# Performance work log

Hardware: AMD Instinct MI355X
Metric: run time of the kernel (lower is better)

The kernel has to match this reference:

```python
import jax
import jax.numpy as jnp
from jax import lax

D_MODEL = 1024
BATCH = 8
SEQ = 2048
DEPTH = 1

GRID_W = 64
CTX_LEN = 256
POOL_GROUPS = 4
POOL_WINDOWS = (2, 4, 8, 16)
POOL_WIDTH = D_MODEL // 2
POOL_GROUP_DIM = POOL_WIDTH // POOL_GROUPS
RET_HEADS = 8
RET_QK_DIM = D_MODEL // 16
RET_V_DIM = D_MODEL // 8
RET_QK_WIDTH = RET_HEADS * RET_QK_DIM
RET_V_WIDTH = RET_HEADS * RET_V_DIM
RET_CHUNK = 128
K_SCALE = RET_QK_DIM ** -0.5
ROPE_BASE = 10000.0
D_FF = ((8 * D_MODEL + 3 * 256 - 1) // (3 * 256)) * 256
EPS = 1e-6

P_OFF = 0
Q_OFF = P_OFF + POOL_WIDTH
K_OFF = Q_OFF + RET_QK_WIDTH
V_OFF = K_OFF + RET_QK_WIDTH
G_OFF = V_OFF + RET_V_WIDTH
GA_OFF = G_OFF + RET_V_WIDTH
GB_OFF = GA_OFF + D_MODEL
IN_WIDTH = GB_OFF + D_MODEL


def rms_norm(x, gain):
    xf = x.astype(jnp.float32)
    y = xf * lax.rsqrt(jnp.mean(xf * xf, axis=-1, keepdims=True) + EPS)
    return (y * gain.astype(jnp.float32)).astype(x.dtype)


def modulate(h, shift, scale):
    return h * (1.0 + scale) + shift


def swiglu(h, w1, w3, w2):
    return (jax.nn.silu(h @ w1) * (h @ w3)) @ w2


def centred_box_mean(u, window, axis):
    n = u.shape[axis]
    cs = jnp.cumsum(u.astype(jnp.float32), axis=axis)
    pad = [(0, 0)] * u.ndim
    pad[axis] = (1, 0)
    cs = jnp.pad(cs, pad)
    pos = jnp.arange(n)
    lo = jnp.clip(pos - window // 2, 0, n)
    hi = jnp.clip(pos + (window - window // 2), 0, n)
    total = jnp.take(cs, hi, axis=axis) - jnp.take(cs, lo, axis=axis)
    shape = [1] * u.ndim
    shape[axis] = n
    count = (hi - lo).astype(jnp.float32).reshape(shape)
    return (total / count).astype(u.dtype)


def pool_mixer(u, rows, w_pool, pool_scale):
    B, L, _ = u.shape
    groups = jnp.split(u, POOL_GROUPS, axis=-1)
    diffs = []
    for g, w in enumerate(POOL_WINDOWS):
        ug = groups[g]
        if rows is None:
            m = centred_box_mean(ug, w, 1)
        else:
            grid = ug.reshape(B, rows, GRID_W, POOL_GROUP_DIM)
            m = centred_box_mean(centred_box_mean(grid, w, 2), w, 1).reshape(B, L, POOL_GROUP_DIM)
        diffs.append(m - ug)
    d = jnp.stack(diffs, axis=2)
    y = jnp.einsum('blgc,gcd->blgd', d, w_pool)
    return y.reshape(B, L, POOL_WIDTH) * pool_scale


def rope_2d(length, dtype):
    t = jnp.arange(length)
    row = (t // GRID_W).astype(jnp.float32)
    col = (t % GRID_W).astype(jnp.float32)
    n_freq = RET_QK_DIM // 4
    inv_freq = ROPE_BASE ** (-jnp.arange(n_freq, dtype=jnp.float32) / n_freq)
    ang = jnp.concatenate([row[:, None] * inv_freq, col[:, None] * inv_freq], axis=-1)
    return jnp.cos(ang).astype(dtype), jnp.sin(ang).astype(dtype)


def apply_rope(t, cos, sin):
    half = t.shape[-1] // 2
    t1, t2 = t[..., :half], t[..., half:]
    cos = cos[None, :, None, :]
    sin = sin[None, :, None, :]
    return jnp.concatenate([t1 * cos - t2 * sin, t1 * sin + t2 * cos], axis=-1)


def chunk_retention(q, k, v, log_gamma, s0, include_diag):
    B, L, H, _ = q.shape
    Dv = v.shape[-1]
    C = RET_CHUNK
    n = L // C
    lg = log_gamma.astype(jnp.float32)
    idx = jnp.arange(C, dtype=jnp.float32)
    diff = idx[:, None] - idx[None, :]
    keep = (diff >= 0) if include_diag else (diff > 0)
    intra = jnp.where(keep[None], jnp.exp(lg[:, None, None] * jnp.maximum(diff, 0.0)[None]), 0.0).astype(q.dtype)
    q_dec = jnp.exp(lg[:, None] * (idx + 1.0)).astype(q.dtype)
    k_dec = jnp.exp(lg[:, None] * (C - 1.0 - idx)).astype(q.dtype)
    c_dec = jnp.exp(lg * C).astype(q.dtype)

    def to_chunks(t):
        return t.reshape(B, n, C, H, t.shape[-1]).transpose(1, 0, 3, 2, 4)

    def step(state, chunk):
        qi, ki, vi = chunk
        scores = jnp.einsum('bhqd,bhkd->bhqk', qi, ki) * intra[None]
        out = (jnp.einsum('bhqk,bhkv->bhqv', scores, vi)
               + jnp.einsum('bhqd,bhdv->bhqv', qi * q_dec[None, :, :, None], state))
        state = (state * c_dec[None, :, None, None]
                 + jnp.einsum('bhkd,bhkv->bhdv', ki * k_dec[None, :, :, None], vi))
        return state, out

    _, out = lax.scan(step, s0, (to_chunks(q), to_chunks(k), to_chunks(v)))
    return out.transpose(1, 0, 3, 2, 4).reshape(B, L, H, Dv)


def bidir_retention(q, k, v, lg_f, lg_b, s_f, s_b):
    y_f = chunk_retention(q, k, v, lg_f, s_f, True)
    y_b = chunk_retention(jnp.flip(q, 1), jnp.flip(k, 1), jnp.flip(v, 1), lg_b, s_b, False)
    return y_f + jnp.flip(y_b, 1)


def context_final_states(k, v, lg_f, lg_b):
    Lc = k.shape[1]
    pos = jnp.arange(Lc, dtype=jnp.float32)
    w_f = jnp.exp(lg_f.astype(jnp.float32)[:, None] * (Lc - 1.0 - pos)).astype(k.dtype)
    w_b = jnp.exp(lg_b.astype(jnp.float32)[:, None] * pos).astype(k.dtype)
    s_f = jnp.einsum('hl,blhd,blhv->bhdv', w_f, k, v)
    s_b = jnp.einsum('hl,blhd,blhv->bhdv', w_b, k, v)
    return s_f, s_b


def head_group_norm(y, gain):
    B, L, H, Dv = y.shape
    yf = y.astype(jnp.float32)
    mu = jnp.mean(yf, axis=-1, keepdims=True)
    var = jnp.mean(jnp.square(yf - mu), axis=-1, keepdims=True)
    yn = ((yf - mu) * lax.rsqrt(var + EPS)).reshape(B, L, H * Dv)
    return (yn * gain.astype(jnp.float32)).astype(y.dtype)


def token_mixers(z, rows, rope, s_f, s_b, lg_f, lg_b, w_pool, pool_scale, gn_w, w_pa, w_rb, w_o):
    B, L, _ = z.shape
    u = z[..., P_OFF:Q_OFF]
    q = z[..., Q_OFF:K_OFF].reshape(B, L, RET_HEADS, RET_QK_DIM)
    k = z[..., K_OFF:V_OFF].reshape(B, L, RET_HEADS, RET_QK_DIM) * K_SCALE
    v = z[..., V_OFF:G_OFF].reshape(B, L, RET_HEADS, RET_V_DIM)
    g = z[..., G_OFF:GA_OFF]
    gate_a = jax.nn.sigmoid(z[..., GA_OFF:GB_OFF])
    gate_b = jax.nn.sigmoid(z[..., GB_OFF:IN_WIDTH])
    branch_a = pool_mixer(u, rows, w_pool, pool_scale) @ w_pa
    if rope is not None:
        q = apply_rope(q, rope[0], rope[1])
        k = apply_rope(k, rope[0], rope[1])
    y = bidir_retention(q, k, v, lg_f, lg_b, s_f, s_b)
    y = head_group_norm(y, gn_w) * jax.nn.silu(g)
    branch_b = y @ w_rb
    return (gate_a * branch_a + gate_b * branch_b) @ w_o


def setup_inputs(seed: int = 0) -> dict:
    key = jax.random.key(seed)
    ks = jax.random.split(key, 21)

    def nrm(k, shape, scale):
        return jax.random.normal(k, shape, jnp.float32) * scale

    decay_logit = jnp.log(2.0 ** (5.0 + jnp.arange(RET_HEADS, dtype=jnp.float32)) - 1.0)
    return {
        'x': nrm(ks[0], (BATCH, SEQ, D_MODEL), 1.0),
        'c': nrm(ks[1], (BATCH, D_MODEL), 1.0),
        'ctx': nrm(ks[2], (BATCH, CTX_LEN, D_MODEL), 1.0),
        'c_ctx': nrm(ks[3], (D_MODEL,), 1.0),
        'w_ada': nrm(ks[4], (DEPTH, D_MODEL, 6 * D_MODEL), 0.5 * D_MODEL ** -0.5),
        'b_ada': nrm(ks[5], (DEPTH, 6 * D_MODEL), 0.01),
        'norm_mix': 1.0 + nrm(ks[6], (DEPTH, D_MODEL), 0.05),
        'norm_ffn': 1.0 + nrm(ks[7], (DEPTH, D_MODEL), 0.05),
        'w_in': nrm(ks[8], (DEPTH, D_MODEL, IN_WIDTH), D_MODEL ** -0.5),
        'w_pool': nrm(ks[9], (DEPTH, POOL_GROUPS, POOL_GROUP_DIM, POOL_GROUP_DIM), POOL_GROUP_DIM ** -0.5),
        'pool_scale': 1.0 + nrm(ks[10], (DEPTH, POOL_WIDTH), 0.1),
        'ret_decay_f': decay_logit + nrm(ks[11], (DEPTH, RET_HEADS), 0.1),
        'ret_decay_b': decay_logit + nrm(ks[12], (DEPTH, RET_HEADS), 0.1),
        'ret_gn_w': 1.0 + nrm(ks[13], (DEPTH, RET_V_WIDTH), 0.05),
        'w_pa': nrm(ks[14], (DEPTH, POOL_WIDTH, D_MODEL), POOL_WIDTH ** -0.5),
        'w_rb': nrm(ks[15], (DEPTH, RET_V_WIDTH, D_MODEL), RET_V_WIDTH ** -0.5),
        'w_o': nrm(ks[16], (DEPTH, D_MODEL, D_MODEL), D_MODEL ** -0.5),
        'w_ff1': nrm(ks[17], (DEPTH, D_MODEL, D_FF), D_MODEL ** -0.5),
        'w_ff3': nrm(ks[18], (DEPTH, D_MODEL, D_FF), D_MODEL ** -0.5),
        'w_ff2': nrm(ks[19], (DEPTH, D_FF, D_MODEL), D_FF ** -0.5),
        'norm_final': 1.0 + nrm(ks[20], (D_MODEL,), 0.05),
    }


def reference(x, c, ctx, c_ctx, w_ada, b_ada, norm_mix, norm_ffn, w_in, w_pool, pool_scale,
              ret_decay_f, ret_decay_b, ret_gn_w, w_pa, w_rb, w_o, w_ff1, w_ff3, w_ff2, norm_final):
    B, L, _ = x.shape
    rows = L // GRID_W
    rope = rope_2d(L, x.dtype)
    silu_c = jax.nn.silu(c)
    silu_cc = jax.nn.silu(c_ctx)
    for l in range(DEPTH):
        update_ctx = l < DEPTH - 1
        mod = silu_c @ w_ada[l] + b_ada[l]
        sh_m, sc_m, g_m, sh_f, sc_f, g_f = [m[:, None, :] for m in jnp.split(mod, 6, axis=-1)]
        mod_c = silu_cc @ w_ada[l] + b_ada[l]
        shc_m, scc_m, gc_m, shc_f, scc_f, gc_f = jnp.split(mod_c, 6, axis=-1)
        lg_f = jax.nn.log_sigmoid(ret_decay_f[l])
        lg_b = jax.nn.log_sigmoid(ret_decay_b[l])
        mixer_params = (lg_f, lg_b, w_pool[l], pool_scale[l], ret_gn_w[l], w_pa[l], w_rb[l], w_o[l])

        hc = modulate(rms_norm(ctx, norm_mix[l]), shc_m, scc_m)
        if update_ctx:
            zc = hc @ w_in[l]
            kc_raw, vc_raw = zc[..., K_OFF:V_OFF], zc[..., V_OFF:G_OFF]
        else:
            kvc = hc @ w_in[l][:, K_OFF:G_OFF]
            kc_raw, vc_raw = kvc[..., :RET_QK_WIDTH], kvc[..., RET_QK_WIDTH:]
        Lc = ctx.shape[1]
        kc = kc_raw.reshape(B, Lc, RET_HEADS, RET_QK_DIM) * K_SCALE
        vc = vc_raw.reshape(B, Lc, RET_HEADS, RET_V_DIM)
        s_f, s_b = context_final_states(kc, vc, lg_f, lg_b)

        h = modulate(rms_norm(x, norm_mix[l]), sh_m, sc_m)
        x = x + g_m * token_mixers(h @ w_in[l], rows, rope, s_f, s_b, *mixer_params)
        h = modulate(rms_norm(x, norm_ffn[l]), sh_f, sc_f)
        x = x + g_f * swiglu(h, w_ff1[l], w_ff3[l], w_ff2[l])

        if update_ctx:
            zero_state = jnp.zeros((B, RET_HEADS, RET_QK_DIM, RET_V_DIM), ctx.dtype)
            ctx = ctx + gc_m * token_mixers(zc, None, None, zero_state, zero_state, *mixer_params)
            hc = modulate(rms_norm(ctx, norm_ffn[l]), shc_f, scc_f)
            ctx = ctx + gc_f * swiglu(hc, w_ff1[l], w_ff3[l], w_ff2[l])
    return rms_norm(x, norm_final)
```

## Files before the change

kernel.hip:

```cpp
#include <hip/hip_runtime.h>
#include <hip/hip_cooperative_groups.h>
#include <cstdio>
#include <cstdint>
namespace cg = cooperative_groups;

#ifndef MK_PER_PHASE
#define MK_PER_PHASE 0
#endif

namespace pg8 {
#define PG8_LAS __attribute__((address_space(3)))
typedef unsigned short bf16_t;
typedef short bf16x8 __attribute__((ext_vector_type(8)));
typedef float f32x4 __attribute__((ext_vector_type(4)));
typedef unsigned u32x4 __attribute__((ext_vector_type(4)));
constexpr int BM = 256, BK = 64, HALF = 128, HTB = HALF * BK * 2  , STAGE_BYTES = 8 * HTB, NXCD = 8, WGM = 8;

__host__ __device__ __forceinline__ int lds_byte(int r, int c) { const int st = (r >> 4) * 2 + (c >> 5), rr = r & 15, cc = c & 31, ob = rr * 64 + cc * 2; return st * 1024 + (ob ^ (((ob >> 9) & 1) << 5)); }
__host__ __device__ __forceinline__ void stage_rc(int b, int& R, int& C) { const int st = b / 1024, sb = b % 1024, swz = sb ^ (((sb >> 9) & 1) << 5); R = (st >> 1) * 16 + swz / 64; C = (st & 1) * 32 + (swz % 64) / 2; }
__host__ __device__ __forceinline__ int perm32(int rho) { const int n = rho >> 4, i = rho & 15; return 8 * (i >> 2) + 4 * n + (i & 3); }

struct Unit { int pm, pn, g; };
struct Gemm { const bf16_t* A; const bf16_t* Bt; const bf16_t* A2; const bf16_t* Bt2; int K;
    __device__ __forceinline__ const char* abase(const Unit& u) const { return (const char*)(u.g ? A2 : A) + (size_t)u.pm * (size_t)(2 * HALF) * K * 2; }
// ... 319 lines not shown
        for (int b = 0; b < 9; ++b) acc[b] += __int_as_float(__builtin_amdgcn_readlane(__float_as_int(sv[b]), kk)) * wv[kk]; }
#pragma unroll
    for (int b = 0; b < 9; ++b) MODP[((size_t)kc * 9 + b) * MODW + col] = acc[b];
}

template <int U> __device__ __forceinline__ void norm_rows_bf16(const float* src0, bf16* dst0, int r, int rend, int rstride, const f32x4 (&gs)[4], const f32x4 (&sh)[4], int lane) {
    for (; r < rend; r += U * rstride) {
        f32x4 v[U][4];
#pragma unroll
        for (int u = 0; u < U; ++u) if (r + u * rstride < rend) {
#pragma unroll
            for (int j = 0; j < 4; ++j) v[u][j] = *(const f32x4*)(src0 + (size_t)(r + u * rstride) * DM + 4 * lane + 256 * j); }
#pragma unroll
        for (int u = 0; u < U; ++u) if (r + u * rstride < rend) {
            float ss = 0.f;
#pragma unroll
            for (int j = 0; j < 4; ++j) ss += (v[u][j].x * v[u][j].x + v[u][j].y * v[u][j].y) + (v[u][j].z * v[u][j].z + v[u][j].w * v[u][j].w);
            const float rstd = rsqrtf(wave_sum(ss) * (1.f / DM) + EPS);
            bf16* dst = dst0 + (size_t)(r + u * rstride) * DM;
#pragma unroll
            for (int j = 0; j < 4; ++j) { const f32x4 o = v[u][j] * rstd * gs[j] + sh[j]; u32x2 w; w.x = pk2(o.x, o.y); w.y = pk2(o.z, o.w); *(u32x2*)(dst + 4 * lane + 256 * j) = w; } }
    }
}
__device__ __forceinline__ void p1_norm(LAS unsigned char* lds, const float* __restrict__ x, const float* __restrict__ ctx, const float* __restrict__ gain, const float* __restrict__ b_ada, const float* MODP,
                                         bf16* H, bf16* HC, int bx, int G, int tid, int wave, int lane) {
    LAS float* tab = (LAS float*)lds;
    const int total = MT + MCX, per = (total + G - 1) / G, r1 = ((bx + 1) * per < total) ? (bx + 1) * per : total;
    int r = bx * per;
    while (r < r1) {
        const int b = (r < MT) ? (r >> 11) : 8, bend = (b < 8) ? (b + 1) * SL : total, rend = (r1 < bend) ? r1 : bend;
        {   const int col = 2 * tid; f32x2_t s = *(const f32x2_t*)(b_ada + col), c = *(const f32x2_t*)(b_ada + DM + col);
#pragma unroll
            for (int kc = 0; kc < NKC; ++kc) { s += *(const f32x2_t*)(MODP + ((size_t)kc * 9 + b) * MODW + col); c += *(const f32x2_t*)(MODP + ((size_t)kc * 9 + b) * MODW + DM + col); }
            const f32x2_t g = *(const f32x2_t*)(gain + col);
            tab[col] = g.x * (1.f + c.x); tab[col + 1] = g.y * (1.f + c.y); tab[DM + col] = s.x; tab[DM + col + 1] = s.y; }
        __syncthreads();
        f32x4 gs[4], sh[4];
#pragma unroll
        for (int j = 0; j < 4; ++j) { gs[j] = *(const LAS f32x4*)(tab + 4 * lane + 256 * j); sh[j] = *(const LAS f32x4*)(tab + DM + 4 * lane + 256 * j); }
        if (b < 8) norm_rows_bf16<3>(x, H, r + wave, rend, NWAVES, gs, sh, lane);
        else norm_rows_bf16<3>(ctx - (size_t)MT * DM, HC - (size_t)MT * DM, r + wave, rend, NWAVES, gs, sh, lane);
        __syncthreads();
        r = rend;
    }
}
__device__ __forceinline__ void p8_norm(const float* x1, const float* __restrict__ gain, const float* MOD, bf16* H2, int bx, int G, int wave, int lane) {
    const int per = (MT + G - 1) / G, r1 = ((bx + 1) * per < MT) ? (bx + 1) * per : MT;
    int r = bx * per;
    while (r < r1) {
        const int b = r >> 11, bend = (b + 1) * SL, rend = (r1 < bend) ? r1 : bend;
        f32x4 gs[4], sh[4];
#pragma unroll
        for (int j = 0; j < 4; ++j) { const int col = 4 * lane + 256 * j;
            const f32x4 s = *(const f32x4*)(MOD + (size_t)b * MODW + 3 * DM + col), c = *(const f32x4*)(MOD + (size_t)b * MODW + 4 * DM + col), g = *(const f32x4*)(gain + col);
            sh[j] = s; gs[j] = g * (c + 1.0f); }
        norm_rows_bf16<4>(x1, H2, r + wave, rend, NWAVES, gs, sh, lane);
        r = rend;
    }
}
__device__ __forceinline__ void p11_norm(float* out, const float* __restrict__ gain, int gw, int NGW, int lane) {
    f32x4 g[4];
#pragma unroll
    for (int j = 0; j < 4; ++j) g[j] = *(const f32x4*)(gain + 4 * lane + 256 * j);
    constexpr int U = 4;
    for (int r = gw; r < MT; r += U * NGW) {
        f32x4 v[U][4];
#pragma unroll
        for (int u = 0; u < U; ++u) if (r + u * NGW < MT) {
#pragma unroll
            for (int j = 0; j < 4; ++j) v[u][j] = *(const f32x4*)(out + (size_t)(r + u * NGW) * DM + 4 * lane + 256 * j); }
#pragma unroll
        for (int u = 0; u < U; ++u) if (r + u * NGW < MT) {
            float ss = 0.f;
#pragma unroll
            for (int j = 0; j < 4; ++j) ss += (v[u][j].x * v[u][j].x + v[u][j].y * v[u][j].y) + (v[u][j].z * v[u][j].z + v[u][j].w * v[u][j].w);
            const float rstd = rsqrtf(wave_sum(ss) * (1.f / DM) + EPS);
            float* p = out + (size_t)(r + u * NGW) * DM;
#pragma unroll
            for (int j = 0; j < 4; ++j) *(f32x4*)(p + 4 * lane + 256 * j) = v[u][j] * rstd * g[j]; }
    }
}

__device__ __forceinline__ int vt_off(int v, int j) { return v * 272 + ((((j >> 3) ^ (v >> 3)) & 15) << 4) + (j & 7) * 2; }
__device__ __forceinline__ void stage_vt(LAS unsigned char* vt, const bf16* vbase, int ld, int tid) {
    const int vseg = tid & 15, j0 = (tid >> 4) * 4;
    u32x4 r[4];
#pragma unroll
    for (int jj = 0; jj < 4; ++jj) r[jj] = *(const u32x4*)(vbase + (size_t)(j0 + jj) * ld + vseg * 8);
#pragma unroll
    for (int e2 = 0; e2 < 4; ++e2) {
        const unsigned a0 = r[0][e2], a1 = r[1][e2], a2 = r[2][e2], a3 = r[3][e2];
        u32x2 lo, hi; lo.x = (a0 & 0xffffu) | (a1 << 16); lo.y = (a2 & 0xffffu) | (a3 << 16); hi.x = (a0 >> 16) | (a1 & 0xffff0000u); hi.y = (a2 >> 16) | (a3 & 0xffff0000u);
        const int v = vseg * 8 + 2 * e2;
        *(LAS u32x2*)(vt + vt_off(v, j0)) = lo; *(LAS u32x2*)(vt + vt_off(v + 1, j0)) = hi;
    }
}
__device__ __forceinline__ void rope_cs(int tok, int f, float& cs, float& sn) {
    const float pos = (float)((f < 16) ? (tok >> 6) : (tok & 63));
    const float ang = pos * ex2(-(float)(f & 15) * 0.8304820237218406f);
    cs = __cosf(ang); sn = __sinf(ang);
}
__device__ __forceinline__ void a_item(LAS unsigned char* lds, const bf16* Z, const bf16* ZC, bf16* AT, float lgf2, float lgb2, int b, int h, int pos, int tid, int wave, int lane) {
    LAS unsigned char* Vt = lds; LAS unsigned char* Kt = lds + 34816;
    const bool lat = pos >= 2; const int c = pos - 2;
    const bf16* kbase = lat ? Z + ((size_t)b * SL + c * 128) * INW + K_OFF + h * DK : ZC + ((size_t)b * LCX + pos * 128) * 1536 + h * DK;
    const bf16* vbase = lat ? Z + ((size_t)b * SL + c * 128) * INW + V_OFF + h * DV : ZC + ((size_t)b * LCX + pos * 128) * 1536 + 512 + h * DV;
    const int ld = lat ? INW : 1536;
    stage_vt(Vt, vbase, ld, tid);
    if (tid < 256) {
        const int tt = tid & 127, dir = tid >> 7, ds = tt & 3, j0 = (tt >> 2) * 4, d0 = ds * 8;
        const float lg2 = dir ? lgb2 : lgf2;
        unsigned p1[8][2], p2[8][2];
#pragma unroll
        for (int jp = 0; jp < 2; ++jp) {
            float o1[2][8], o2[2][8];
#pragma unroll
            for (int q = 0; q < 2; ++q) { const int j = j0 + 2 * jp + q;
                float x1[8], x2[8]; unpack8(*(const u32x4*)(kbase + (size_t)j * ld + d0), x1); unpack8(*(const u32x4*)(kbase + (size_t)j * ld + 32 + d0), x2);
                const float dec = ex2(lg2 * (float)(dir ? j : 127 - j)) * 0.125f;
#pragma unroll
                for (int e = 0; e < 8; ++e) {
                    float a = x1[e], bb = x2[e];
                    if (lat) { float cs, sn; rope_cs(c * 128 + j, d0 + e, cs, sn); const float t1 = a * cs - bb * sn, t2 = a * sn + bb * cs; a = t1; bb = t2; }
                    o1[q][e] = a * dec; o2[q][e] = bb * dec; } }
#pragma unroll
            for (int e = 0; e < 8; ++e) { p1[e][jp] = pk2(o1[0][e], o1[1][e]); p2[e][jp] = pk2(o2[0][e], o2[1][e]); }
        }
#pragma unroll
        for (int e = 0; e < 8; ++e) { u32x2 w1, w2; w1.x = p1[e][0]; w1.y = p1[e][1]; w2.x = p2[e][0]; w2.y = p2[e][1];
            *(LAS u32x2*)(Kt + vt_off(dir * 64 + d0 + e, j0)) = w1; *(LAS u32x2*)(Kt + vt_off(dir * 64 + 32 + d0 + e, j0)) = w2; }
    }
    __syncthreads();
    const int fr = lane & 15, fq = lane >> 4;
    f32x4 acc[8];
#pragma unroll
    for (int ct = 0; ct < 8; ++ct) acc[ct] = (f32x4){0.f, 0.f, 0.f, 0.f};
#pragma unroll
    for (int ks = 0; ks < 4; ++ks) {
        const bf16x8 a = *(const LAS bf16x8*)(Vt + vt_off(16 * wave + fr, 32 * ks + 8 * fq));
#pragma unroll
        for (int ct = 0; ct < 8; ++ct) { const bf16x8 bb = *(const LAS bf16x8*)(Kt + vt_off(16 * ct + fr, 32 * ks + 8 * fq)); acc[ct] = __builtin_amdgcn_mfma_f32_16x16x32_bf16(a, bb, acc[ct], 0, 0, 0); }
    }
    bf16* ob = AT + ((size_t)((b * NH + h) * NPOS + pos)) * 16384;
#pragma unroll
    for (int ct = 0; ct < 8; ++ct)
#pragma unroll
        for (int r = 0; r < 4; ++r) ob[(16 * wave + 4 * fq + r) * 128 + 16 * ct + fr] = f2bf(acc[ct][r]);
    __syncthreads();
}
__device__ __forceinline__ void pool_item(LAS unsigned char* lds, const bf16* Z, bf16* Db, int b, int g, int r, int chh, int tid) {
    LAS float* cs = (LAS float*)lds;
    const int c = tid >> 3, sg = tid & 7, ch0 = g * 128 + chh * 64 + sg * 8, hw = 1 << g;
    const int rlo = (r - hw > 0) ? r - hw : 0, rhi = (r + hw < 32) ? r + hw : 32, clo = (c - hw > 0) ? c - hw : 0, chi = (c + hw < 64) ? c + hw : 64;
    float sum[8], own[8];
#pragma unroll
    for (int e = 0; e < 8; ++e) { sum[e] = 0.f; own[e] = 0.f; }
    for (int rr = rlo; rr < rhi; ++rr) {
        float x[8]; unpack8(*(const u32x4*)(Z + ((size_t)b * SL + rr * 64 + c) * INW + ch0), x);
#pragma unroll
        for (int e = 0; e < 8; ++e) { sum[e] += x[e]; if (rr == r) own[e] = x[e]; }
    }
    *(LAS f32x4*)(cs + c * 68 + sg * 8) = (f32x4){sum[0], sum[1], sum[2], sum[3]}; *(LAS f32x4*)(cs + c * 68 + sg * 8 + 4) = (f32x4){sum[4], sum[5], sum[6], sum[7]};
    __syncthreads();
    f32x4 h0 = (f32x4){0.f, 0.f, 0.f, 0.f}, h1 = h0;
    for (int cc = clo; cc < chi; ++cc) { h0 += *(const LAS f32x4*)(cs + cc * 68 + sg * 8); h1 += *(const LAS f32x4*)(cs + cc * 68 + sg * 8 + 4); }
    const float inv = 1.f / (float)((rhi - rlo) * (chi - clo));
    float o[8];
#pragma unroll
    for (int e = 0; e < 4; ++e) { o[e] = h0[e] * inv - own[e]; o[4 + e] = h1[e] * inv - own[4 + e]; }
    *(u32x4*)(Db + ((size_t)b * SL + r * 64 + c) * PWD + ch0) = pack8(o);
    __syncthreads();
}
__device__ __forceinline__ void scan_item(const bf16* AT, bf16* ST, float lgf2, float lgb2, int bh, int q, int tid) {
    const int e0 = q * 4096 + tid * 8; const bool dirb = ((tid & 15) >= 8);
    const float cd = ex2((dirb ? lgb2 : lgf2) * 128.f);
    const bf16* ab = AT + (size_t)bh * NPOS * 16384 + e0; bf16* sb = ST + (size_t)bh * NCH * 16384 + e0;
    float S[8];
#pragma unroll
    for (int e = 0; e < 8; ++e) S[e] = 0.f;
#pragma unroll
    for (int s = 0; s < NPOS; ++s) {
        if (s >= 2) { const int cc = dirb ? 17 - s : s - 2; *(u32x4*)(sb + (size_t)cc * 16384) = pack8(S); }
        if (s < NPOS - 1) { const int posr = dirb ? (s < 2 ? 1 - s : 19 - s) : s; float a[8]; unpack8(*(const u32x4*)(ab + (size_t)posr * 16384), a);
#pragma unroll
            for (int e = 0; e < 8; ++e) S[e] = cd * S[e] + a[e]; }
    }
}
#define WG_BARRIER() do { asm volatile("s_waitcnt lgkmcnt(0)" ::: "memory"); __builtin_amdgcn_s_barrier(); asm volatile("" ::: "memory"); } while (0)
struct R3Pre { u32x4 q1, q2, k1, k2, v[4]; };
__device__ __forceinline__ void r3_load(R3Pre& p, const bf16* Z, const bf16* ST, int it, int tid, int wave, int lane) {
    const int bh = it >> 4, c = it & 15, b = bh >> 3, h = bh & 7; const size_t grow0 = (size_t)b * SL + c * 128;
    {   const bf16* zr = Z + (grow0 + (tid >> 2)) * INW + h * DK + (tid & 3) * 8;
        p.q1 = *(const u32x4*)(zr + Q_OFF); p.q2 = *(const u32x4*)(zr + Q_OFF + 32); p.k1 = *(const u32x4*)(zr + K_OFF); p.k2 = *(const u32x4*)(zr + K_OFF + 32); }
    {   const bf16* vb = Z + (grow0 + (tid >> 4) * 4) * INW + V_OFF + h * DV + (tid & 15) * 8;
#pragma unroll
        for (int jj = 0; jj < 4; ++jj) p.v[jj] = *(const u32x4*)(vb + (size_t)jj * INW); }
}
__device__ __forceinline__ void vt_write(LAS unsigned char* vt, const u32x4 (&r)[4], int tid) {
    const int vseg = tid & 15, j0 = (tid >> 4) * 4;
#pragma unroll
    for (int e2 = 0; e2 < 4; ++e2) {
        const unsigned a0 = r[0][e2], a1 = r[1][e2], a2 = r[2][e2], a3 = r[3][e2];
        u32x2 lo, hi; lo.x = (a0 & 0xffffu) | (a1 << 16); lo.y = (a2 & 0xffffu) | (a3 << 16); hi.x = (a0 >> 16) | (a1 & 0xffff0000u); hi.y = (a2 >> 16) | (a3 & 0xffff0000u);
        const int v = vseg * 8 + 2 * e2;
        *(LAS u32x2*)(vt + vt_off(v, j0)) = lo; *(LAS u32x2*)(vt + vt_off(v + 1, j0)) = hi;
    }
}
__device__ __forceinline__ void r3_item(LAS unsigned char* lds, R3Pre& pre, const bf16* Z, const bf16* ST, bf16* YN, const float* __restrict__ gnw, const float* __restrict__ dec_f, const float* __restrict__ dec_b,
                                         int it, int nxt, int tid, int wave, int lane) {
    asm volatile("" : "+v"(tid), "+v"(lane));
    LAS unsigned char* Qs = lds; LAS unsigned char* Ks = lds + 18432; LAS unsigned char* Vt = lds + 36864; LAS unsigned char* Ps = lds + 71680; LAS unsigned char* Ss = lds + 106496;
    const int bh = it >> 4, c = it & 15, b = bh >> 3, h = bh & 7;
    const float lgf2 = log2_sigmoid(dec_f[h]), lgb2 = log2_sigmoid(dec_b[h]);
    const size_t grow0 = (size_t)b * SL + c * 128;
    u32x4 stv[4], gcur[4];
    {   const bf16* sp = ST + ((size_t)(bh * NCH + c)) * 16384;
#pragma unroll
        for (int i = 0; i < 4; ++i) { const int idx = tid + NTHR * i; stv[i] = *(const u32x4*)(sp + (idx >> 4) * 128 + (idx & 15) * 8); } }
#pragma unroll
    for (int i = 0; i < 4; ++i) { const int idx = lane + 64 * i; gcur[i] = *(const u32x4*)(Z + (grow0 + 16 * wave + (idx >> 4)) * INW + G_OFF + h * DV + (idx & 15) * 8); }
    {
        const int row = tid >> 2, d0 = (tid & 3) * 8, tok = c * 128 + row;
        float q1[8], q2[8], k1[8], k2[8];
        unpack8(pre.q1, q1); unpack8(pre.q2, q2); unpack8(pre.k1, k1); unpack8(pre.k2, k2);
        float qa[8], qb[8], ka[8], kb[8];
#pragma unroll
        for (int e = 0; e < 8; ++e) { float cs, sn; rope_cs(tok, d0 + e, cs, sn);
            qa[e] = q1[e] * cs - q2[e] * sn; qb[e] = q1[e] * sn + q2[e] * cs;
            ka[e] = (k1[e] * cs - k2[e] * sn) * 0.125f; kb[e] = (k1[e] * sn + k2[e] * cs) * 0.125f; }
        *(LAS u32x4*)(Qs + row * 144 + d0 * 2) = pack8(qa); *(LAS u32x4*)(Qs + row * 144 + (32 + d0) * 2) = pack8(qb);
        *(LAS u32x4*)(Ks + row * 144 + d0 * 2) = pack8(ka); *(LAS u32x4*)(Ks + row * 144 + (32 + d0) * 2) = pack8(kb);
    }
    vt_write(Vt, pre.v, tid);
#pragma unroll
    for (int i = 0; i < 4; ++i) { const int idx = tid + NTHR * i; *(LAS u32x4*)(Ss + (idx >> 4) * 272 + (idx & 15) * 16) = stv[i]; }
    if (nxt >= 0) r3_load(pre, Z, ST, nxt, tid, wave, lane);
    WG_BARRIER();
    const int fr = lane & 15, fq = lane >> 4, i0 = 16 * wave;
    f32x4 s[8];
#pragma unroll
    for (int ct = 0; ct < 8; ++ct) s[ct] = (f32x4){0.f, 0.f, 0.f, 0.f};
#pragma unroll
    for (int ks = 0; ks < 2; ++ks) {
        const bf16x8 a = *(const LAS bf16x8*)(Qs + (i0 + fr) * 144 + (32 * ks + 8 * fq) * 2);
#pragma unroll
        for (int ct = 0; ct < 8; ++ct) { const bf16x8 bb = *(const LAS bf16x8*)(Ks + (16 * ct + fr) * 144 + (32 * ks + 8 * fq) * 2); s[ct] = __builtin_amdgcn_mfma_f32_16x16x32_bf16(a, bb, s[ct], 0, 0, 0); }
    }
#pragma unroll
    for (int ct = 0; ct < 8; ++ct)
#pragma unroll
        for (int r = 0; r < 4; ++r) { const int i = i0 + 4 * fq + r, j = 16 * ct + fr, df = i - j;
            const float dv = ex2(df >= 0 ? lgf2 * (float)df : lgb2 * (float)(-df));
            *(LAS bf16*)(Ps + i * 272 + j * 2) = f2bf(s[ct][r] * dv); }
    asm volatile("s_waitcnt lgkmcnt(0)" ::: "memory");
    f32x4 o[8];
#pragma unroll
    for (int vt = 0; vt < 8; ++vt) o[vt] = (f32x4){0.f, 0.f, 0.f, 0.f};
#pragma unroll
    for (int ks = 0; ks < 4; ++ks) {
        const bf16x8 a = *(const LAS bf16x8*)(Ps + (i0 + fr) * 272 + (32 * ks + 8 * fq) * 2);
#pragma unroll
        for (int vt = 0; vt < 8; ++vt) { const bf16x8 bb = *(const LAS bf16x8*)(Vt + vt_off(16 * vt + fr, 32 * ks + 8 * fq)); o[vt] = __builtin_amdgcn_mfma_f32_16x16x32_bf16(a, bb, o[vt], 0, 0, 0); }
    }
    {   const int il = i0 + fr; const float dff = ex2(lgf2 * (float)(il + 1)), dbb = ex2(lgb2 * (float)(128 - il));
#pragma unroll
        for (int ks = 0; ks < 4; ++ks) {
            float qv[8]; unpack8(*(const LAS u32x4*)(Qs + il * 144 + (32 * (ks & 1) + 8 * fq) * 2), qv);
            const float dec = (ks < 2) ? dff : dbb;
#pragma unroll
            for (int e = 0; e < 8; ++e) qv[e] *= dec;
            const u32x4 pa = pack8(qv); const bf16x8 a = __builtin_bit_cast(bf16x8, pa);
#pragma unroll
            for (int vt = 0; vt < 8; ++vt) { const bf16x8 bb = *(const LAS bf16x8*)(Ss + (16 * vt + fr) * 272 + (32 * ks + 8 * fq) * 2); o[vt] = __builtin_amdgcn_mfma_f32_16x16x32_bf16(a, bb, o[vt], 0, 0, 0); }
        }
    }
    float gw_[8];
#pragma unroll
    for (int vt = 0; vt < 8; ++vt) gw_[vt] = gnw[h * DV + 16 * vt + fr];
#pragma unroll
    for (int r = 0; r < 4; ++r) {
        float sm = 0.f;
#pragma unroll
        for (int vt = 0; vt < 8; ++vt) sm += o[vt][r];
        sm += __shfl_xor(sm, 1); sm += __shfl_xor(sm, 2); sm += __shfl_xor(sm, 4); sm += __shfl_xor(sm, 8);
        const float mu = sm * (1.f / DV); float vs = 0.f;
#pragma unroll
        for (int vt = 0; vt < 8; ++vt) { const float d = o[vt][r] - mu; vs += d * d; }
        vs += __shfl_xor(vs, 1); vs += __shfl_xor(vs, 2); vs += __shfl_xor(vs, 4); vs += __shfl_xor(vs, 8);
        const float rstd = rsqrtf(vs * (1.f / DV) + EPS);
// ... 60 lines not shown
        const unsigned gen = old / nloc;
        if (old + 1u == (gen + 1u) * nloc) {
            __builtin_amdgcn_fence(__ATOMIC_RELEASE, "agent");
            asm volatile("s_waitcnt vmcnt(0)" ::: "memory");
            const unsigned og = xb_add(&bar[XB_TOP], 1u);
            const unsigned tg = og / nx;
            if (og + 1u == (tg + 1u) * nx) xb_add(&bar[XB_TOPGEN], 1u);
            else XB_SPIN(xb_ld(&bar[XB_TOPGEN]) == tg, bar);
            __builtin_amdgcn_fence(__ATOMIC_ACQUIRE, "agent");
            xb_add(&bar[XB_XGEN(b.x)], 1u);
            asm volatile("s_waitcnt vmcnt(0)" ::: "memory");
        } else {
            XB_SPIN(xb_ld(&bar[XB_XGEN(b.x)]) == gen, bar);
            __builtin_amdgcn_fence(__ATOMIC_ACQUIRE, "agent");
            asm volatile("s_waitcnt vmcnt(0)" ::: "memory");
        }
    }
    __syncthreads();
}

struct Args { const float* in[21]; float* out; unsigned char* ws; int ph_lo, ph_hi; };
__global__ void __launch_bounds__(NTHR) mk_fwd(Args args) {
    extern __shared__ __attribute__((aligned(16))) unsigned char lds_raw[];
    LAS unsigned char* lds = (LAS unsigned char*)lds_raw;
    cg::grid_group grid = cg::this_grid();
    const int tid = threadIdx.x, lane = tid & 63, wave = __builtin_amdgcn_readfirstlane(tid >> 6);
    const int G = gridDim.x, bx = blockIdx.x, gw = bx * NWAVES + wave, NGW = G * NWAVES;
    const float* x = args.in[0]; const float* cnd = args.in[1]; const float* ctx = args.in[2]; const float* cctx = args.in[3];
    const float* w_ada = args.in[4]; const float* b_ada = args.in[5]; const float* norm_mix = args.in[6]; const float* norm_ffn = args.in[7];
    const float* w_in = args.in[8]; const float* w_pool = args.in[9]; const float* pscale = args.in[10]; const float* dec_f = args.in[11]; const float* dec_b = args.in[12];
    const float* gn_w = args.in[13]; const float* w_pa = args.in[14]; const float* w_rb = args.in[15]; const float* w_o = args.in[16];
    const float* w_ff1 = args.in[17]; const float* w_ff3 = args.in[18]; const float* w_ff2 = args.in[19]; const float* norm_final = args.in[20];
    float* out = args.out; unsigned char* ws = args.ws;
    bf16* W13T = (bf16*)(ws + WS_W13); bf16* W2T = (bf16*)(ws + WS_W2); bf16* WcT = (bf16*)(ws + WS_WCOMB); bf16* WrbT = (bf16*)(ws + WS_WRB); bf16* WoT = (bf16*)(ws + WS_WO);
    float* MODP = (float*)(ws + WS_MODP); float* MOD = (float*)(ws + WS_MOD);
    bf16* Z = (bf16*)(ws + WS_Z); bf16* WinT = (bf16*)(ws + WS_WIN); bf16* H = (bf16*)(ws + WS_H); bf16* HC = (bf16*)(ws + WS_HC); bf16* ZC = (bf16*)(ws + WS_ZC);
    bf16* Db = (bf16*)(ws + WS_D); bf16* ST = (bf16*)(ws + WS_ST); bf16* MG = (bf16*)(ws + WS_MERGED); bf16* H2 = (bf16*)(ws + WS_H2); bf16* HMID = (bf16*)(ws + WS_HMID);
    bf16* AT = (bf16*)out; bf16* YN = (bf16*)out;
    const int lo = args.ph_lo, hi = args.ph_hi;
    const bool one_launch = (hi - lo) > 1;
    volatile LAS unsigned* xst = (volatile LAS unsigned*)(lds + LDS_BYTES - 64);
    unsigned* xbar = (unsigned*)ws;
    if (one_launch) {
        if (tid == 0) { xst[0] = 0u; xst[1] = 0u; }
        if (bx == 0) for (int i = tid; i < XCD_BAR_WORDS; i += NTHR) __hip_atomic_store(xbar + i, 0u, __ATOMIC_RELAXED, __HIP_MEMORY_SCOPE_AGENT);
        __syncthreads();
    }
    XcdBarrier xb; xb.bar = xbar; xb.x = 0; xb.st = xst;
#define IN(k) (lo <= (k) && (k) < hi)
#define SEAM(k) do { if (IN(k) && IN((k) + 1)) { if ((k) == 0) { grid.sync(); xb = xcd_barrier_post(xbar, xst); } else xcd_barrier(xb); } } while (0)

    if (IN(0)) for (int rep_ = 0; rep_ < REPS[0]; ++rep_) {
        LAS float* scr = (LAS float*)(lds + wave * 16384);
        constexpr int I_ADA = 96 * NKC, I_WC = 512, I_IN = (DM / 64) * (INW / 32), I_F1 = (DM / 64) * (DFF / 32), I_F2 = (DFF / 64) * (DM / 32), I_SQ = (DM / 64) * (DM / 32);
        constexpr int NIT = I_ADA + I_WC + I_IN + 2 * I_F1 + I_F2 + 2 * I_SQ;
        for (int it = gw; it < NIT; it += NGW) {
            int r = it;
            if (r < I_ADA) { ada_item(cnd, cctx, w_ada, MODP, r, lane); continue; } r -= I_ADA;
            if (r < I_WC) { wcomb_item(w_pool, pscale, w_pa, WcT, r, lane); continue; } r -= I_WC;
            if (r < I_IN) { transpose_item(w_in, DM, INW, WinT, 0, scr, r, lane); continue; } r -= I_IN;
            if (r < I_F1) { transpose_item(w_ff1, DM, DFF, W13T, 1, scr, r, lane); continue; } r -= I_F1;
            if (r < I_F1) { transpose_item(w_ff3, DM, DFF, W13T, 2, scr, r, lane); continue; } r -= I_F1;
            if (r < I_F2) { transpose_item(w_ff2, DFF, DM, W2T, 0, scr, r, lane); continue; } r -= I_F2;
            if (r < I_SQ) { transpose_item(w_rb, DM, DM, WrbT, 0, scr, r, lane); continue; } r -= I_SQ;
            transpose_item(w_o, DM, DM, WoT, 0, scr, r, lane);
        }
    }
    SEAM(0);
    if (IN(1)) for (int rep_ = 0; rep_ < REPS[1]; ++rep_) {
        p1_norm(lds, x, ctx, norm_mix, b_ada, MODP, H, HC, bx, G, tid, wave, lane);
        for (int i = bx * NTHR + tid; i < 9 * MODW; i += G * NTHR) { float s = b_ada[i % MODW];
#pragma unroll
            for (int kc = 0; kc < NKC; ++kc) s += MODP[(size_t)kc * 9 * MODW + i];
            MOD[i] = s; }
    }
    SEAM(1);
    if (IN(2)) for (int rep_ = 0; rep_ < REPS[2]; ++rep_) {
        pg8::Gemm g{H, WinT, HC, WinT + (size_t)K_OFF * DM, DM}; pg8::StaticOrder S; S.init(MT, INW, G, bx, MCX, 1536);
        EpiZ E{Z, ZC};
        pg8::gemm_phase<EpiZ, pg8::StaticOrder, true, true>(lds, g, S, E);
    }
    SEAM(2);
    if (IN(3)) for (int rep_ = 0; rep_ < REPS[3]; ++rep_) {
        constexpr int N_A = NB * NH * NPOS, N_P = NB * 4 * 32 * 2;
        for (int it = bx; it < N_A + N_P; it += G) {
            if (it < N_A) { const int bh = it / NPOS, pos = it % NPOS, b = bh >> 3, h = bh & 7;
                a_item(lds, Z, ZC, AT, log2_sigmoid(dec_f[h]), log2_sigmoid(dec_b[h]), b, h, pos, tid, wave, lane); }
            else { const int r_ = it - N_A, g = 3 - (r_ >> 9), rem = r_ & 511, b = rem >> 6, rr = (rem >> 1) & 31, chh = rem & 1;
                pool_item(lds, Z, Db, b, g, rr, chh, tid); }
        }
    }
    SEAM(3);
    if (IN(4)) for (int rep_ = 0; rep_ < REPS[4]; ++rep_) {
        for (int it = bx; it < NB * NH * 4; it += G) { const int bh = it >> 2, q = it & 3, h = bh & 7;
            scan_item(AT, ST, log2_sigmoid(dec_f[h]), log2_sigmoid(dec_b[h]), bh, q, tid); }
    }
    SEAM(4);
    if (IN(5)) for (int rep_ = 0; rep_ < REPS[5]; ++rep_) {
        constexpr int N_R = NB * NH * NCH;
        R3Pre pre; int it = bx;
        if (it < N_R) r3_load(pre, Z, ST, it, tid, wave, lane);
        while (it < N_R) { const int nx = it + G; r3_item(lds, pre, Z, ST, YN, gn_w, dec_f, dec_b, it, nx < N_R ? nx : -1, tid, wave, lane); it = nx; }
    }
    SEAM(5);
    if (IN(6)) for (int rep_ = 0; rep_ < REPS[6]; ++rep_) {
        { pg8::Gemm g{Db, WcT, Db, WcT, PWD}; pg8::StaticOrder S; S.init(MT, DM, G, bx); EpiGate<false> E{Z, GA_OFF, MG};
          pg8::gemm_phase<EpiGate<false>, pg8::StaticOrder, true, true>(lds, g, S, E); }
        { pg8::Gemm g{YN, WrbT, YN, WrbT, DM}; pg8::StaticOrder S; S.init(MT, DM, G, bx); EpiGate<true> E{Z, GB_OFF, MG};
          pg8::gemm_phase<EpiGate<true>, pg8::StaticOrder, true, true>(lds, g, S, E); }
    }
    SEAM(6);
    if (IN(7)) for (int rep_ = 0; rep_ < REPS[7]; ++rep_) {
        pg8::Gemm g{MG, WoT, MG, WoT, DM}; pg8::StaticOrder S; S.init(MT, DM, G, bx); EpiRes E{x, out, MOD, 2 * DM};
        pg8::gemm_phase<EpiRes, pg8::StaticOrder, true, true>(lds, g, S, E);
    }
    SEAM(7);
    if (IN(8)) for (int rep_ = 0; rep_ < REPS[8]; ++rep_) p8_norm(out, norm_ffn, MOD, H2, bx, G, wave, lane);
    SEAM(8);
    if (IN(9)) for (int rep_ = 0; rep_ < REPS[9]; ++rep_) {
        pg8::Gemm g{H2, W13T, H2, W13T, DM}; pg8::StaticOrder S; S.init(MT, 2 * DFF, G, bx); EpiSwiglu E{HMID};
        pg8::gemm_phase<EpiSwiglu, pg8::StaticOrder, true, true>(lds, g, S, E);
    }
    SEAM(9);
    if (IN(10)) for (int rep_ = 0; rep_ < REPS[10]; ++rep_) {
        pg8::Gemm g{HMID, W2T, HMID, W2T, DFF}; pg8::StaticOrder S; S.init(MT, DM, G, bx); EpiRes E{out, out, MOD, 5 * DM};
        pg8::gemm_phase<EpiRes, pg8::StaticOrder, true, true>(lds, g, S, E);
    }
    SEAM(10);
    if (IN(11)) p11_norm(out, norm_final, gw, NGW, lane);
#undef IN
#undef SEAM
}

extern "C" void kernel_launch(void* const* d_in, const int* in_sizes, int n_in, void* d_out, int out_size, void* d_ws, size_t ws_size, hipStream_t stream) {
    static int grid = 0;
    if (grid == 0) {
        if (n_in != 21 || out_size != MT * DM || ws_size < WS_END) { fprintf(stderr, "kernel_launch: unexpected problem (n_in %d, out %d, ws %zu)\n", n_in, out_size, ws_size); grid = -1; return; }
        int dev = 0, cus = 0, per_cu = 0;
        (void)hipGetDevice(&dev); (void)hipDeviceGetAttribute(&cus, hipDeviceAttributeMultiprocessorCount, dev);
        if (hipFuncSetAttribute((const void*)mk_fwd, hipFuncAttributeMaxDynamicSharedMemorySize, LDS_BYTES) != hipSuccess) { fprintf(stderr, "kernel_launch: hipFuncSetAttribute failed\n"); grid = -1; return; }
        if (hipOccupancyMaxActiveBlocksPerMultiprocessor(&per_cu, (const void*)mk_fwd, NTHR, LDS_BYTES) != hipSuccess || per_cu < 1) per_cu = 1;
        (void)hipGetLastError();
        if (cus <= 0) cus = 256;
        grid = cus * per_cu;
    }
    if (grid < 0) return;
    Args a{};
    for (int i = 0; i < 21; ++i) a.in[i] = (const float*)d_in[i];
    a.out = (float*)d_out; a.ws = (unsigned char*)d_ws;
#if MK_PER_PHASE
    for (int p = 0; p < NPHASE; ++p) { a.ph_lo = p; a.ph_hi = p + 1; hipLaunchKernelGGL(mk_fwd, dim3(grid), dim3(NTHR), LDS_BYTES, stream, a); }
#else
    a.ph_lo = 0; a.ph_hi = NPHASE;
    void* kargs[] = {(void*)&a};
    hipError_t e = hipLaunchCooperativeKernel((const void*)mk_fwd, dim3(grid), dim3(NTHR), kargs, LDS_BYTES, stream);
    if (e != hipSuccess) fprintf(stderr, "kernel_launch: cooperative launch failed: %s (grid %d)\n", hipGetErrorString(e), grid);
#endif
}
```

Measured before the change: 865.3 us.

## Prefetch next a_item K/V tiles, stage output via LDS, widen templated pool items

Restructures phase 3 of the persistent kernel. The a_item loop now preloads the next item's K/V into registers while the current item computes, mirroring the r3 pipeline. Each item's output tile is staged through LDS so it can be written to global memory with coalesced 16-byte stores. Pool items now cover 128 channels per item and are templated on the window with fully unrolled, masked row and column loops, which halves the pool item count. The cost is higher register pressure, plus a separate loop for the pool items, which may reduce overlap between the two kinds of work.

```diff
diff --git a/kernel.hip b/kernel.hip
--- a/kernel.hip
+++ b/kernel.hip
@@ -425,11 +425,8 @@
 }
 
 __device__ __forceinline__ int vt_off(int v, int j) { return v * 272 + ((((j >> 3) ^ (v >> 3)) & 15) << 4) + (j & 7) * 2; }
-__device__ __forceinline__ void stage_vt(LAS unsigned char* vt, const bf16* vbase, int ld, int tid) {
+__device__ __forceinline__ void vt_write(LAS unsigned char* vt, const u32x4 (&r)[4], int tid) {
     const int vseg = tid & 15, j0 = (tid >> 4) * 4;
-    u32x4 r[4];
-#pragma unroll
-    for (int jj = 0; jj < 4; ++jj) r[jj] = *(const u32x4*)(vbase + (size_t)(j0 + jj) * ld + vseg * 8);
 #pragma unroll
     for (int e2 = 0; e2 < 4; ++e2) {
         const unsigned a0 = r[0][e2], a1 = r[1][e2], a2 = r[2][e2], a3 = r[3][e2];
@@ -438,28 +435,52 @@
         *(LAS u32x2*)(vt + vt_off(v, j0)) = lo; *(LAS u32x2*)(vt + vt_off(v + 1, j0)) = hi;
     }
 }
+__device__ __forceinline__ void stage_vt(LAS unsigned char* vt, const bf16* vbase, int ld, int tid) {
+    const int vseg = tid & 15, j0 = (tid >> 4) * 4;
+    u32x4 r[4];
+#pragma unroll
+    for (int jj = 0; jj < 4; ++jj) r[jj] = *(const u32x4*)(vbase + (size_t)(j0 + jj) * ld + vseg * 8);
+#pragma unroll
+    for (int e2 = 0; e2 < 4; ++e2) {
+        const unsigned a0 = r[0][e2], a1 = r[1][e2], a2 = r[2][e2], a3 = r[3][e2];
+        u32x2 lo, hi; lo.x = (a0 & 0xffffu) | (a1 << 16); lo.y = (a2 & 0xffffu) | (a3 << 16); hi.x = (a0 >> 16) | (a1 & 0xffff0000u); hi.y = (a2 >> 16) | (a3 & 0xffff0000u);
+        const int v = vseg * 8 + 2 * e2;
+        *(LAS u32x2*)(vt + vt_off(v, j0)) = lo; *(LAS u32x2*)(vt + vt_off(v + 1, j0)) = hi;
+    }
+}
 __device__ __forceinline__ void rope_cs(int tok, int f, float& cs, float& sn) {
     const float pos = (float)((f < 16) ? (tok >> 6) : (tok & 63));
     const float ang = pos * ex2(-(float)(f & 15) * 0.8304820237218406f);
     cs = __cosf(ang); sn = __sinf(ang);
 }
-__device__ __forceinline__ void a_item(LAS unsigned char* lds, const bf16* Z, const bf16* ZC, bf16* AT, float lgf2, float lgb2, int b, int h, int pos, int tid, int wave, int lane) {
-    LAS unsigned char* Vt = lds; LAS unsigned char* Kt = lds + 34816;
-    const bool lat = pos >= 2; const int c = pos - 2;
+#define WG_BARRIER() do { asm volatile("s_waitcnt lgkmcnt(0)" ::: "memory"); __builtin_amdgcn_s_barrier(); asm volatile("" ::: "memory"); } while (0)
+struct APre { u32x4 v[4]; u32x4 k[8]; };
+__device__ __forceinline__ void a_load(APre& p, const bf16* Z, const bf16* ZC, int it, int tid) {
+    const int bh = it / NPOS, pos = it % NPOS, b = bh >> 3, h = bh & 7; const bool lat = pos >= 2; const int c = pos - 2;
     const bf16* kbase = lat ? Z + ((size_t)b * SL + c * 128) * INW + K_OFF + h * DK : ZC + ((size_t)b * LCX + pos * 128) * 1536 + h * DK;
     const bf16* vbase = lat ? Z + ((size_t)b * SL + c * 128) * INW + V_OFF + h * DV : ZC + ((size_t)b * LCX + pos * 128) * 1536 + 512 + h * DV;
     const int ld = lat ? INW : 1536;
-    stage_vt(Vt, vbase, ld, tid);
+#pragma unroll
+    for (int jj = 0; jj < 4; ++jj) p.v[jj] = *(const u32x4*)(vbase + (size_t)((tid >> 4) * 4 + jj) * ld + (tid & 15) * 8);
+    if (tid < 256) { const int tt = tid & 127, j0 = (tt >> 2) * 4, d0 = (tt & 3) * 8;
+#pragma unroll
+        for (int jj = 0; jj < 4; ++jj) { p.k[2 * jj] = *(const u32x4*)(kbase + (size_t)(j0 + jj) * ld + d0); p.k[2 * jj + 1] = *(const u32x4*)(kbase + (size_t)(j0 + jj) * ld + 32 + d0); } }
+}
+__device__ __forceinline__ void a_item(LAS unsigned char* lds, APre& pre, const bf16* Z, const bf16* ZC, bf16* AT, const float* __restrict__ dec_f, const float* __restrict__ dec_b, int it, int nxt, int tid, int wave, int lane) {
+    asm volatile("" : "+v"(tid), "+v"(lane));
+    LAS unsigned char* Vt = lds; LAS unsigned char* Kt = lds + 34816;
+    const int bh = it / NPOS, pos = it % NPOS, h = bh & 7; const bool lat = pos >= 2; const int c = pos - 2;
+    vt_write(Vt, pre.v, tid);
     if (tid < 256) {
-        const int tt = tid & 127, dir = tid >> 7, ds = tt & 3, j0 = (tt >> 2) * 4, d0 = ds * 8;
-        const float lg2 = dir ? lgb2 : lgf2;
+        const int tt = tid & 127, dir = tid >> 7, j0 = (tt >> 2) * 4, d0 = (tt & 3) * 8;
+        const float lg2 = log2_sigmoid(dir ? dec_b[h] : dec_f[h]);
         unsigned p1[8][2], p2[8][2];
 #pragma unroll
         for (int jp = 0; jp < 2; ++jp) {
             float o1[2][8], o2[2][8];
 #pragma unroll
             for (int q = 0; q < 2; ++q) { const int j = j0 + 2 * jp + q;
-                float x1[8], x2[8]; unpack8(*(const u32x4*)(kbase + (size_t)j * ld + d0), x1); unpack8(*(const u32x4*)(kbase + (size_t)j * ld + 32 + d0), x2);
+                float x1[8], x2[8]; unpack8(pre.k[2 * (2 * jp + q)], x1); unpack8(pre.k[2 * (2 * jp + q) + 1], x2);
                 const float dec = ex2(lg2 * (float)(dir ? j : 127 - j)) * 0.125f;
 #pragma unroll
                 for (int e = 0; e < 8; ++e) {
@@ -473,7 +494,8 @@
         for (int e = 0; e < 8; ++e) { u32x2 w1, w2; w1.x = p1[e][0]; w1.y = p1[e][1]; w2.x = p2[e][0]; w2.y = p2[e][1];
             *(LAS u32x2*)(Kt + vt_off(dir * 64 + d0 + e, j0)) = w1; *(LAS u32x2*)(Kt + vt_off(dir * 64 + 32 + d0 + e, j0)) = w2; }
     }
-    __syncthreads();
+    if (nxt >= 0) a_load(pre, Z, ZC, nxt, tid);
+    WG_BARRIER();
     const int fr = lane & 15, fq = lane >> 4;
     f32x4 acc[8];
 #pragma unroll
@@ -484,34 +506,54 @@
 #pragma unroll
         for (int ct = 0; ct < 8; ++ct) { const bf16x8 bb = *(const LAS bf16x8*)(Kt + vt_off(16 * ct + fr, 32 * ks + 8 * fq)); acc[ct] = __builtin_amdgcn_mfma_f32_16x16x32_bf16(a, bb, acc[ct], 0, 0, 0); }
     }
-    bf16* ob = AT + ((size_t)((b * NH + h) * NPOS + pos)) * 16384;
 #pragma unroll
     for (int ct = 0; ct < 8; ++ct)
 #pragma unroll
-        for (int r = 0; r < 4; ++r) ob[(16 * wave + 4 * fq + r) * 128 + 16 * ct + fr] = f2bf(acc[ct][r]);
+        for (int r = 0; r < 4; ++r) *(LAS bf16*)(Vt + (16 * wave + 4 * fq + r) * 272 + (16 * ct + fr) * 2) = f2bf(acc[ct][r]);
+    asm volatile("s_waitcnt lgkmcnt(0)" ::: "memory");
+    bf16* ob = AT + (size_t)it * 16384;
+#pragma unroll
+    for (int i = 0; i < 4; ++i) { const int idx = lane + 64 * i, row = 16 * wave + (idx >> 4), seg = idx & 15;
+        *(u32x4*)(ob + row * 128 + seg * 8) = *(const LAS u32x4*)(Vt + row * 272 + seg * 16); }
+    WG_BARRIER();
+}
+template <int GG> __device__ __forceinline__ void pool_item(LAS unsigned char* lds, const bf16* Z, bf16* Db, int b, int r, int tid) {
+    constexpr int hw = 1 << GG, W = 2 * hw, SLAB = (W < 8) ? W : 8;
+    asm volatile("" : "+v"(tid));
+    LAS float* cs = (LAS float*)lds;
+    const int c = tid >> 3, sg = tid & 7, ch0 = GG * 128 + sg * 8;
+    const int rlo = (r - hw > 0) ? r - hw : 0, rhi = (r + hw < 32) ? r + hw : 32, clo = (c - hw > 0) ? c - hw : 0, chi = (c + hw < 64) ? c + hw : 64;
+    float sum[16], own[16];
+#pragma unroll
+    for (int e = 0; e < 16; ++e) { sum[e] = 0.f; own[e] = 0.f; }
+    const bf16* zb = Z + ((size_t)b * SL + c) * INW + ch0;
+#pragma unroll
+    for (int k0 = 0; k0 < W; k0 += SLAB) {
+        u32x4 xa[SLAB], xb[SLAB];
+#pragma unroll
+        for (int k = 0; k < SLAB; ++k) { const int rr = r - hw + k0 + k, rc = ((unsigned)rr < 32u) ? rr : r; const bf16* zp = zb + (size_t)rc * 64 * INW; xa[k] = *(const u32x4*)zp; xb[k] = *(const u32x4*)(zp + 64); }
+#pragma unroll
+        for (int k = 0; k < SLAB; ++k) { const int rr = r - hw + k0 + k; const float m = ((unsigned)rr < 32u) ? 1.f : 0.f;
+            float x[8], y[8]; unpack8(xa[k], x); unpack8(xb[k], y);
+#pragma unroll
+            for (int e = 0; e < 8; ++e) { sum[e] += m * x[e]; sum[8 + e] += m * y[e]; if (k0 + k == hw) { own[e] = x[e]; own[8 + e] = y[e]; } } }
+    }
+#pragma unroll
+    for (int q = 0; q < 4; ++q) *(LAS f32x4*)(cs + c * 132 + (q >> 1) * 64 + sg * 8 + (q & 1) * 4) = (f32x4){sum[4 * q], sum[4 * q + 1], sum[4 * q + 2], sum[4 * q + 3]};
     __syncthreads();
-}
-__device__ __forceinline__ void pool_item(LAS unsigned char* lds, const bf16* Z, bf16* Db, int b, int g, int r, int chh, int tid) {
-    LAS float* cs = (LAS float*)lds;
-    const int c = tid >> 3, sg = tid & 7, ch0 = g * 128 + chh * 64 + sg * 8, hw = 1 << g;
-    const int rlo = (r - hw > 0) ? r - hw : 0, rhi = (r + hw < 32) ? r + hw : 32, clo = (c - hw > 0) ? c - hw : 0, chi = (c + hw < 64) ? c + hw : 64;
-    float sum[8], own[8];
-#pragma unroll
-    for (int e = 0; e < 8; ++e) { sum[e] = 0.f; own[e] = 0.f; }
-    for (int rr = rlo; rr < rhi; ++rr) {
-        float x[8]; unpack8(*(const u32x4*)(Z + ((size_t)b * SL + rr * 64 + c) * INW + ch0), x);
-#pragma unroll
-        for (int e = 0; e < 8; ++e) { sum[e] += x[e]; if (rr == r) own[e] = x[e]; }
-    }
-    *(LAS f32x4*)(cs + c * 68 + sg * 8) = (f32x4){sum[0], sum[1], sum[2], sum[3]}; *(LAS f32x4*)(cs + c * 68 + sg * 8 + 4) = (f32x4){sum[4], sum[5], sum[6], sum[7]};
-    __syncthreads();
-    f32x4 h0 = (f32x4){0.f, 0.f, 0.f, 0.f}, h1 = h0;
-    for (int cc = clo; cc < chi; ++cc) { h0 += *(const LAS f32x4*)(cs + cc * 68 + sg * 8); h1 += *(const LAS f32x4*)(cs + cc * 68 + sg * 8 + 4); }
+    f32x4 hs[4];
+#pragma unroll
+    for (int q = 0; q < 4; ++q) hs[q] = (f32x4){0.f, 0.f, 0.f, 0.f};
+#pragma unroll
+    for (int k = 0; k < W; ++k) { const int cc = c - hw + k, ccl = ((unsigned)cc < 64u) ? cc : c; const float m = ((unsigned)cc < 64u) ? 1.f : 0.f;
+#pragma unroll
+        for (int q = 0; q < 4; ++q) hs[q] += *(const LAS f32x4*)(cs + ccl * 132 + (q >> 1) * 64 + sg * 8 + (q & 1) * 4) * m; }
     const float inv = 1.f / (float)((rhi - rlo) * (chi - clo));
-    float o[8];
-#pragma unroll
-    for (int e = 0; e < 4; ++e) { o[e] = h0[e] * inv - own[e]; o[4 + e] = h1[e] * inv - own[4 + e]; }
-    *(u32x4*)(Db + ((size_t)b * SL + r * 64 + c) * PWD + ch0) = pack8(o);
+    float o0[8], o1[8];
+#pragma unroll
+    for (int e = 0; e < 4; ++e) { o0[e] = hs[0][e] * inv - own[e]; o0[4 + e] = hs[1][e] * inv - own[4 + e]; o1[e] = hs[2][e] * inv - own[8 + e]; o1[4 + e] = hs[3][e] * inv - own[12 + e]; }
+    bf16* dp = Db + ((size_t)b * SL + r * 64 + c) * PWD + ch0;
+    *(u32x4*)dp = pack8(o0); *(u32x4*)(dp + 64) = pack8(o1);
     __syncthreads();
 }
 __device__ __forceinline__ void scan_item(const bf16* AT, bf16* ST, float lgf2, float lgb2, int bh, int q, int tid) {
@@ -529,7 +571,6 @@
             for (int e = 0; e < 8; ++e) S[e] = cd * S[e] + a[e]; }
     }
 }
-#define WG_BARRIER() do { asm volatile("s_waitcnt lgkmcnt(0)" ::: "memory"); __builtin_amdgcn_s_barrier(); asm volatile("" ::: "memory"); } while (0)
 struct R3Pre { u32x4 q1, q2, k1, k2, v[4]; };
 __device__ __forceinline__ void r3_load(R3Pre& p, const bf16* Z, const bf16* ST, int it, int tid, int wave, int lane) {
     const int bh = it >> 4, c = it & 15, b = bh >> 3, h = bh & 7; const size_t grow0 = (size_t)b * SL + c * 128;
@@ -538,16 +579,6 @@
     {   const bf16* vb = Z + (grow0 + (tid >> 4) * 4) * INW + V_OFF + h * DV + (tid & 15) * 8;
 #pragma unroll
         for (int jj = 0; jj < 4; ++jj) p.v[jj] = *(const u32x4*)(vb + (size_t)jj * INW); }
-}
-__device__ __forceinline__ void vt_write(LAS unsigned char* vt, const u32x4 (&r)[4], int tid) {
-    const int vseg = tid & 15, j0 = (tid >> 4) * 4;
-#pragma unroll
-    for (int e2 = 0; e2 < 4; ++e2) {
-        const unsigned a0 = r[0][e2], a1 = r[1][e2], a2 = r[2][e2], a3 = r[3][e2];
-        u32x2 lo, hi; lo.x = (a0 & 0xffffu) | (a1 << 16); lo.y = (a2 & 0xffffu) | (a3 << 16); hi.x = (a0 >> 16) | (a1 & 0xffff0000u); hi.y = (a2 >> 16) | (a3 & 0xffff0000u);
-        const int v = vseg * 8 + 2 * e2;
-        *(LAS u32x2*)(vt + vt_off(v, j0)) = lo; *(LAS u32x2*)(vt + vt_off(v + 1, j0)) = hi;
-    }
 }
 __device__ __forceinline__ void r3_item(LAS unsigned char* lds, R3Pre& pre, const bf16* Z, const bf16* ST, bf16* YN, const float* __restrict__ gnw, const float* __restrict__ dec_f, const float* __restrict__ dec_b,
                                          int it, int nxt, int tid, int wave, int lane) {
@@ -774,13 +805,12 @@
     }
     SEAM(2);
     if (IN(3)) for (int rep_ = 0; rep_ < REPS[3]; ++rep_) {
-        constexpr int N_A = NB * NH * NPOS, N_P = NB * 4 * 32 * 2;
-        for (int it = bx; it < N_A + N_P; it += G) {
-            if (it < N_A) { const int bh = it / NPOS, pos = it % NPOS, b = bh >> 3, h = bh & 7;
-                a_item(lds, Z, ZC, AT, log2_sigmoid(dec_f[h]), log2_sigmoid(dec_b[h]), b, h, pos, tid, wave, lane); }
-            else { const int r_ = it - N_A, g = 3 - (r_ >> 9), rem = r_ & 511, b = rem >> 6, rr = (rem >> 1) & 31, chh = rem & 1;
-                pool_item(lds, Z, Db, b, g, rr, chh, tid); }
-        }
+        constexpr int N_A = NB * NH * NPOS, N_P = NB * 4 * 32;
+        {   APre pre; int it = bx;
+            if (it < N_A) a_load(pre, Z, ZC, it, tid);
+            while (it < N_A) { const int nx = it + G; a_item(lds, pre, Z, ZC, AT, dec_f, dec_b, it, nx < N_A ? nx : -1, tid, wave, lane); it = nx; } }
+        for (int it = bx; it < N_P; it += G) { const int g = 3 - (it >> 8), rem = it & 255, b = rem >> 5, rr = rem & 31;
+            if (g == 3) pool_item<3>(lds, Z, Db, b, rr, tid); else if (g == 2) pool_item<2>(lds, Z, Db, b, rr, tid); else if (g == 1) pool_item<1>(lds, Z, Db, b, rr, tid); else pool_item<0>(lds, Z, Db, b, rr, tid); }
     }
     SEAM(3);
     if (IN(4)) for (int rep_ = 0; rep_ < REPS[4]; ++rep_) {
```

Measured after the change: 848.3 us. 1.02x faster.
